# Performance work log

Measured on AMD Instinct MI355X. Metric: run time of the kernel, lower is better.

Reference implementation:

```python
"""Hybrid autoregressive decoder trunk of DEPTH layers.
Each layer: RMSNorm -> one combined input projection whose columns are split between
  (a) Mamba-2 SSD head group (z gate, x/B/C with depthwise causal conv, dt; chunked SSD scan; gated RMSNorm)
  (b) multi-scale causal pooling head group (4 channel groups, trailing means over 2/4/8/16 positions minus the token,
      per-group linear map, per-channel scale)
-> concatenation over head groups -> one output projection -> residual add;
RMSNorm -> gated MLP with a width-3 causal depthwise conv between up-projection and activation -> residual add;
per-layer input embedding p[i] projected to D_MODEL, times a sigmoid gate from the normalised residual -> residual add.
Final RMSNorm.
Inputs: x (BATCH, SEQ, D_MODEL), p (DEPTH, BATCH, SEQ, D_PLE), per-layer parameters stacked on a leading DEPTH axis.
Output: (BATCH, SEQ, D_MODEL).
"""
import math
import jax, jax.numpy as jnp
from jax import lax

D_MODEL = 1024
BATCH = 2
SEQ = 16384
DEPTH = 4

D_PLE = 256
SSD_WIDTH = 512
SSD_HEAD_DIM = 64
SSD_HEADS = SSD_WIDTH // SSD_HEAD_DIM
SSD_GROUPS = 2
SSD_STATE = 128
SSD_CONV = 4
SSD_CHUNK = 128
SSD_XBC = SSD_WIDTH + 2 * SSD_GROUPS * SSD_STATE
POOL_WINDOWS = (2, 4, 8, 16)
POOL_WIDTH = D_MODEL - SSD_WIDTH
POOL_GROUP = POOL_WIDTH // len(POOL_WINDOWS)
D_MIX = SSD_WIDTH + POOL_WIDTH
D_IN_PROJ = SSD_WIDTH + SSD_XBC + SSD_HEADS + POOL_WIDTH
D_FF = 2816
FFN_CONV = 3
EPS = 1e-6


def rmsnorm(x, g):
    xf = x.astype(jnp.float32)
    y = xf * lax.rsqrt(jnp.mean(xf * xf, axis=-1, keepdims=True) + EPS)
    return (y * g.astype(jnp.float32)).astype(x.dtype)


def causal_dwconv(x, w, b):
    k_taps = w.shape[0]
    s = x.shape[1]
    xp = jnp.pad(x, ((0, 0), (k_taps - 1, 0), (0, 0)))
    out = b + xp[:, 0:s] * w[0]
    for k in range(1, k_taps):
        out = out + xp[:, k:k + s] * w[k]
    return out


def segsum_exp(a):
    q = a.shape[-1]
    cs = jnp.cumsum(a, axis=-1)
    diff = cs[..., :, None] - cs[..., None, :]
    mask = jnp.tril(jnp.ones((q, q), dtype=bool))
    return jnp.exp(jnp.where(mask, diff, -jnp.inf))


def ssd_scan(x, dt, A, B, C):
    b, l, h, p = x.shape
    g, n = B.shape[-2:]
    e = h // g
    q = SSD_CHUNK
    c = l // q
    X = (x * dt[..., None]).reshape(b, c, q, g, e, p)
    a = (dt * A).reshape(b, c, q, g, e).transpose(0, 3, 4, 1, 2)
    Bc = B.reshape(b, c, q, g, n)
    Cc = C.reshape(b, c, q, g, n)
    a_cs = jnp.cumsum(a, axis=-1)
    CB = jnp.einsum('bclgn,bcsgn->bgcls', Cc, Bc)
    M = CB[:, :, None] * segsum_exp(a)
    y_diag = jnp.einsum('bgecls,bcsgep->bclgep', M, X)
    decay_states = jnp.exp(a_cs[..., -1:] - a_cs).transpose(0, 3, 4, 1, 2)
    states = jnp.einsum('bclgn,bclgep->bcgepn', Bc, X * decay_states[..., None])
    chunk_decay = jnp.exp(a_cs[..., -1])

    def step(s, inp):
        dec, st = inp
        return s * dec[..., None, None] + st, s

    init = jnp.zeros((b, g, e, p, n), jnp.float32)
    _, prev = lax.scan(step, init, (jnp.moveaxis(chunk_decay, -1, 0), jnp.moveaxis(states, 1, 0)))
    y_off = jnp.einsum('bclgn,cbgepn->bclgep', Cc, prev) * jnp.exp(a_cs).transpose(0, 3, 4, 1, 2)[..., None]
    return (y_diag + y_off).reshape(b, l, h, p)


def ssd_branch(z, xbc, dt_raw, conv_w, conv_b, dt_bias, a_log, d_skip, norm_g):
    b, s, _ = z.shape
    f32 = jnp.float32
    xbc = jax.nn.silu(causal_dwconv(xbc, conv_w, conv_b))
    xs, Bm, Cm = jnp.split(xbc, [SSD_WIDTH, SSD_WIDTH + SSD_GROUPS * SSD_STATE], axis=-1)
    dt = jax.nn.softplus(dt_raw.astype(f32) + dt_bias.astype(f32))
    A = -jnp.exp(a_log.astype(f32))
    xh = xs.astype(f32).reshape(b, s, SSD_HEADS, SSD_HEAD_DIM)
    y = ssd_scan(xh, dt, A,
                 Bm.astype(f32).reshape(b, s, SSD_GROUPS, SSD_STATE),
                 Cm.astype(f32).reshape(b, s, SSD_GROUPS, SSD_STATE))
    y = y + xh * d_skip.astype(f32)[:, None]
    y = y.reshape(b, s, SSD_WIDTH) * jax.nn.silu(z.astype(f32))
    gs = SSD_WIDTH // SSD_GROUPS
    y = rmsnorm(y.reshape(b, s, SSD_GROUPS, gs), norm_g.reshape(SSD_GROUPS, gs))
    return y.reshape(b, s, SSD_WIDTH).astype(z.dtype)


def pool_branch(u, pool_w, pool_scale):
    b, s, _ = u.shape
    f32 = jnp.float32
    uf = u.astype(f32).reshape(b, s, len(POOL_WINDOWS), POOL_GROUP)
    cs = jnp.cumsum(uf, axis=1)
    pos = jnp.arange(1, s + 1, dtype=f32)
    outs = []
    for gi, w in enumerate(POOL_WINDOWS):
        c = cs[:, :, gi]
        lag = jnp.pad(c, ((0, 0), (w, 0), (0, 0)))[:, :s]
        mean = (c - lag) / jnp.minimum(pos, float(w))[:, None]
        outs.append(mean - uf[:, :, gi])
    pooled = jnp.stack(outs, axis=2)
    mixed = jnp.einsum('bsgc,gcd->bsgd', pooled, pool_w.astype(f32))
    return (mixed.reshape(b, s, POOL_WIDTH) * pool_scale.astype(f32)).astype(u.dtype)


def conv_ffn(h, w_up, conv_w, conv_b, w_down):
    up = causal_dwconv(h @ w_up, conv_w, conv_b)
    gate, val = jnp.split(up, 2, axis=-1)
    return (jax.nn.gelu(gate) * val) @ w_down


def setup_inputs(seed: int = 0) -> dict:
    key = jax.random.key(seed)
    ks = jax.random.split(key, 24)
    f32 = jnp.float32
    L = DEPTH

    def nrm(k, shape, scale):
        return jax.random.normal(k, shape, f32) * scale

    def gain(k, shape):
        return 1.0 + 0.02 * jax.random.normal(k, shape, f32)

    dt0 = jnp.exp(jax.random.uniform(ks[5], (L, SSD_HEADS), f32, math.log(1e-3), math.log(1e-1)))
    return {
        'x': jax.random.normal(ks[0], (BATCH, SEQ, D_MODEL), f32),
        'p': jax.random.normal(ks[1], (DEPTH, BATCH, SEQ, D_PLE), f32),
        'mix_norm_g': gain(ks[2], (L, D_MODEL)),
        'w_in': nrm(ks[3], (L, D_MODEL, D_IN_PROJ), D_MODEL ** -0.5),
        'ssd_conv_w': nrm(ks[4], (L, SSD_CONV, SSD_XBC), SSD_CONV ** -0.5),
        'ssd_conv_b': nrm(ks[6], (L, SSD_XBC), 0.02),
        'ssd_dt_bias': dt0 + jnp.log(-jnp.expm1(-dt0)),
        'ssd_a_log': jnp.log(jax.random.uniform(ks[7], (L, SSD_HEADS), f32, 1.0, 16.0)),
        'ssd_d': gain(ks[8], (L, SSD_HEADS)),
        'ssd_norm_g': gain(ks[9], (L, SSD_WIDTH)),
        'pool_w': nrm(ks[10], (L, len(POOL_WINDOWS), POOL_GROUP, POOL_GROUP), POOL_GROUP ** -0.5),
        'pool_scale': gain(ks[11], (L, POOL_WIDTH)),
        'w_out': nrm(ks[12], (L, D_MIX, D_MODEL), D_MIX ** -0.5),
        'ffn_norm_g': gain(ks[13], (L, D_MODEL)),
        'ffn_w_up': nrm(ks[14], (L, D_MODEL, 2 * D_FF), D_MODEL ** -0.5),
        'ffn_conv_w': nrm(ks[15], (L, FFN_CONV, 2 * D_FF), FFN_CONV ** -0.5),
        'ffn_conv_b': nrm(ks[16], (L, 2 * D_FF), 0.02),
        'ffn_w_down': nrm(ks[17], (L, D_FF, D_MODEL), D_FF ** -0.5),
        'ple_norm_g': gain(ks[18], (L, D_MODEL)),
        'ple_w_gate': nrm(ks[19], (L, D_MODEL, D_MODEL), D_MODEL ** -0.5),
        'ple_w_proj': nrm(ks[20], (L, D_PLE, D_MODEL), D_PLE ** -0.5),
        'final_norm_g': gain(ks[21], (D_MODEL,)),
    }


def reference(x, p, mix_norm_g, w_in, ssd_conv_w, ssd_conv_b, ssd_dt_bias, ssd_a_log, ssd_d, ssd_norm_g,
              pool_w, pool_scale, w_out, ffn_norm_g, ffn_w_up, ffn_conv_w, ffn_conv_b, ffn_w_down,
              ple_norm_g, ple_w_gate, ple_w_proj, final_norm_g):
    h = x
    splits = [SSD_WIDTH, SSD_WIDTH + SSD_XBC, SSD_WIDTH + SSD_XBC + SSD_HEADS]
    for i in range(DEPTH):
        proj = rmsnorm(h, mix_norm_g[i]) @ w_in[i]
        z, xbc, dt_raw, u = jnp.split(proj, splits, axis=-1)
        y_ssd = ssd_branch(z, xbc, dt_raw, ssd_conv_w[i], ssd_conv_b[i], ssd_dt_bias[i],
                           ssd_a_log[i], ssd_d[i], ssd_norm_g[i])
        y_pool = pool_branch(u, pool_w[i], pool_scale[i])
        h = h + jnp.concatenate([y_ssd, y_pool], axis=-1) @ w_out[i]
        h = h + conv_ffn(rmsnorm(h, ffn_norm_g[i]), ffn_w_up[i], ffn_conv_w[i], ffn_conv_b[i], ffn_w_down[i])
        h = h + (p[i] @ ple_w_proj[i]) * jax.nn.sigmoid(rmsnorm(h, ple_norm_g[i]) @ ple_w_gate[i])
    return rmsnorm(h, final_norm_g)
```

## Files before the change

### kernel.hip

```cpp
#include <hip/hip_runtime.h>
#include <hip/hip_cooperative_groups.h>
#include <cstdio>
#include <cstdint>
namespace cg = cooperative_groups;
namespace pg8 {
#define PG8_LAS __attribute__((address_space(3)))
typedef unsigned short bf16_t;
typedef short bf16x8 __attribute__((ext_vector_type(8)));
typedef float f32x4 __attribute__((ext_vector_type(4)));
typedef unsigned u32x4 __attribute__((ext_vector_type(4)));
constexpr int BM = 256, BK = 64, HALF = 128, HTB = HALF * BK * 2  , STAGE_BYTES = 8 * HTB, NXCD = 8, WGM = 8;

__host__ __device__ __forceinline__ int lds_byte(int r, int c) { const int st = (r >> 4) * 2 + (c >> 5), rr = r & 15, cc = c & 31, ob = rr * 64 + cc * 2; return st * 1024 + (ob ^ (((ob >> 9) & 1) << 5)); }
__host__ __device__ __forceinline__ void stage_rc(int b, int& R, int& C) { const int st = b / 1024, sb = b % 1024, swz = sb ^ (((sb >> 9) & 1) << 5); R = (st >> 1) * 16 + swz / 64; C = (st & 1) * 32 + (swz % 64) / 2; }
__host__ __device__ __forceinline__ int perm32(int rho) { const int n = rho >> 4, i = rho & 15; return 8 * (i >> 2) + 4 * n + (i & 3); }

struct Unit { int pm, pn; };
struct Gemm { const bf16_t* A; const bf16_t* Bt; int M, N, K; };

struct StaticOrder {
    int nM, nN, nwg, G, c;
    __host__ __device__ void init(int M, int N, int G_, int c_) { nM = M / BM; nN = N / BM; nwg = nM * nN; G = G_; c = c_; }
    __host__ __device__ bool next(int i, Unit& u) const {
        const long L = (long)i * G + c; if (L >= nwg) return false;
// ... 363 lines not shown
        tr_item(W, ldw, WT, Kd, 64 * kb, 32 * nb, sc0, ks, ns, scr, lane);
    }
    __syncthreads();
    for (int job = bid; job < NL * 64; job += G) {
        const int l = job >> 6, gi = (job >> 4) & 3, nc = job & 15;
        LAS float* pwl = (LAS float*)lds;
        const float* pw = P.pool_w + (size_t)(l * 4 + gi) * 128 * 128; const float* sc = P.pool_scale + l * 512 + gi * 128;
        for (int i = tid; i < 4096; i += 512) { f32x4 v = *(const f32x4*)(pw + 4 * i); const f32x4 s4 = *(const f32x4*)(sc + ((4 * i) & 127)); v = v * s4; *(LAS f32x4*)(pwl + 4 * i) = v; }
        __syncthreads();
        const int n = nc * 64 + lane, cg = wave;
        const float* wo = P.w_out + (size_t)l * 1024 * 1024 + (size_t)(512 + gi * 128) * 1024 + n;
        float a[16];
#pragma unroll
        for (int jj = 0; jj < 16; ++jj) a[jj] = 0.f;
#pragma unroll 2
        for (int d4 = 0; d4 < 32; ++d4) {
            const float w0 = wo[(size_t)(4 * d4) * 1024], w1 = wo[(size_t)(4 * d4 + 1) * 1024], w2 = wo[(size_t)(4 * d4 + 2) * 1024], w3 = wo[(size_t)(4 * d4 + 3) * 1024];
#pragma unroll
            for (int jj = 0; jj < 16; ++jj) { const f32x4 p4 = *(const LAS f32x4*)(pwl + (cg * 16 + jj) * 128 + 4 * d4); a[jj] += (p4.x * w0 + p4.y * w1) + (p4.z * w2 + p4.w * w3); }
        }
        u32x4 o0, o1; o0.x = cvt_pk_bf16(a[0], a[1]); o0.y = cvt_pk_bf16(a[2], a[3]); o0.z = cvt_pk_bf16(a[4], a[5]); o0.w = cvt_pk_bf16(a[6], a[7]);
        o1.x = cvt_pk_bf16(a[8], a[9]); o1.y = cvt_pk_bf16(a[10], a[11]); o1.z = cvt_pk_bf16(a[12], a[13]); o1.w = cvt_pk_bf16(a[14], a[15]);
        bf16_t* dst = wt + (size_t)l * WLAYER + WOUT + (size_t)n * 1024 + 512 + gi * 128 + cg * 16;
        *(u32x4*)dst = o0; *(u32x4*)(dst + 8) = o1;
        __syncthreads();
    }
    for (int idx = bid * 512 + tid; idx < NL * 16 * 1024; idx += G * 512) {
        const int l = idx >> 14, j = (idx >> 10) & 15, k = idx & 1023;
        const float v = j < 8 ? P.w_in[(size_t)l * 1024 * 2056 + (size_t)k * 2056 + 1536 + j] * P.mix_g[l * 1024 + k] : 0.f;
        wt[(size_t)l * WLAYER + WDT + j * 1024 + k] = f2bf(v);
    }
    {
        const f32x4* ps = (const f32x4*)P.p; bf16_t* pb = (bf16_t*)P.out; const int NT = G * 512; constexpr int NV = NL * T * DPLE / 4;
        for (int idx = bid * 512 + tid; idx < NV; idx += 8 * NT) {
            f32x4 v[8];
#pragma unroll
            for (int k = 0; k < 8; ++k) if (idx + k * NT < NV) v[k] = __builtin_nontemporal_load(ps + idx + k * NT);
#pragma unroll
            for (int k = 0; k < 8; ++k) if (idx + k * NT < NV) { u32x2 w; w.x = cvt_pk_bf16(v[k].x, v[k].y); w.y = cvt_pk_bf16(v[k].z, v[k].w); *(u32x2*)(pb + (size_t)(idx + k * NT) * 4) = w; }
        }
    }
    bf16_t* hb0 = (bf16_t*)(P.ws + OFF_HB0); float* ss0 = (float*)(P.ws + OFF_SS);
    for (int row = gw; row < T; row += NGW) {
        const f32x4* xr = (const f32x4*)(P.x + (size_t)row * D) + lane; float s = 0.f;
#pragma unroll
        for (int j = 0; j < 4; ++j) { const f32x4 v = xr[64 * j]; s += (v.x * v.x + v.y * v.y) + (v.z * v.z + v.w * v.w);
            u32x2 w; w.x = cvt_pk_bf16(v.x, v.y); w.y = cvt_pk_bf16(v.z, v.w); *(u32x2*)(hb0 + (size_t)row * D + 4 * lane + 256 * j) = w; }
        s = wave_sum(s);
        if (lane < 16) ss0[(size_t)row * 16 + lane] = lane == 0 ? s : 0.f;
    }
}

#define MFMA32(a, b, c) __builtin_amdgcn_mfma_f32_32x32x16_bf16((a), (b), (c), 0, 0, 0)
__device__ __forceinline__ void conv_load(const bf16_t* proj, long row0, int tl0, bool seqstart, int pcol, unsigned (&v)[11]) {
#pragma unroll
    for (int i = 0; i < 11; ++i) { const int tl = tl0 - 3 + i; v[i] = (tl >= 0 || !seqstart) ? *(const unsigned*)(proj + (size_t)(row0 + tl) * NPROJ + pcol) : 0u; }
}
__device__ __forceinline__ void conv_apply(const unsigned (&v)[11], const float* cw, const float* cb, int xch, float (&o0)[8], float (&o1)[8]) {
    const f32x2 w0 = *(const f32x2*)(cw + xch), w1 = *(const f32x2*)(cw + 1024 + xch), w2 = *(const f32x2*)(cw + 2048 + xch), w3 = *(const f32x2*)(cw + 3072 + xch), bb = *(const f32x2*)(cb + xch);
#pragma unroll
    for (int i = 0; i < 8; ++i) {
        const float a = bb.x + w0.x * bf_lo(v[i]) + w1.x * bf_lo(v[i + 1]) + w2.x * bf_lo(v[i + 2]) + w3.x * bf_lo(v[i + 3]);
        const float b = bb.y + w0.y * bf_hi(v[i]) + w1.y * bf_hi(v[i + 1]) + w2.y * bf_hi(v[i + 2]) + w3.y * bf_hi(v[i + 3]);
        o0[i] = silu_f(a); o1[i] = silu_f(b); }
}
__device__ __forceinline__ float chunk_cumsum(LAS float* dtT, LAS float* acs, int wave, int lane, float Ah) {
    float last = 0.f;
    if (wave < 4) {
        const float a0 = dtT[wave * 128 + 2 * lane] * Ah, a1 = dtT[wave * 128 + 2 * lane + 1] * Ah; float v = a0 + a1;
#pragma unroll
        for (int o = 1; o < 64; o <<= 1) { const float t = __shfl_up(v, o); if (lane >= o) v += t; }
        acs[wave * 128 + 2 * lane] = v - a1; acs[wave * 128 + 2 * lane + 1] = v;
        last = __shfl(v, 63);
    }
    return last;
}
struct SsdCtx { const bf16_t* proj; const bf16_t* hb; const float* ss; const bf16_t* wdt; const float* cw; const float* cb; const float* dt_bias; const float* a_log; const float* d_skip; const float* norm_g;
                bf16_t* states; float* dtbuf; float* cdecay; bf16_t* mix; const bf16_t* pwt; };

__device__ __forceinline__ void ssd_s1_job(const SsdCtx& C, LAS unsigned char* lds, int b, int c, int g) {
    int tid_ = threadIdx.x; asm volatile("" : "+v"(tid_)); const int tid = tid_, lane = tid & 63, wave = tid >> 6;
    LAS bf16_t* XdT = (LAS bf16_t*)lds; LAS bf16_t* BT = (LAS bf16_t*)(lds + 256 * PIT * 2);
    LAS float* dtT = (LAS float*)(lds + 139264); LAS float* acs = dtT + 512;
    const long row0 = (long)b * SEQ + c * 128;
    {
        pg8::f32x4 acc = {0.f, 0.f, 0.f, 0.f};
        const bf16_t* ar = C.hb + (size_t)(row0 + 16 * wave + (lane & 15)) * D + 8 * (lane >> 4);
        const bf16_t* br = C.wdt + (size_t)(lane & 15) * D + 8 * (lane >> 4);
#pragma unroll 1
        for (int kb = 0; kb < 4; ++kb) {
            bf16x8 a[8], bb[8];
#pragma unroll
            for (int i = 0; i < 8; ++i) { a[i] = __builtin_nontemporal_load((const bf16x8*)(ar + 256 * kb + 32 * i)); bb[i] = *(const bf16x8*)(br + 256 * kb + 32 * i); }
#pragma unroll
            for (int i = 0; i < 8; ++i) acc = __builtin_amdgcn_mfma_f32_16x16x32_bf16(a[i], bb[i], acc, 0, 0, 0);
        }
        const int head = lane & 15;
        if (head >= 4 * g && head < 4 * g + 4) {
            const float bias = C.dt_bias[head];
#pragma unroll
            for (int rg = 0; rg < 4; ++rg) { const int tok = 16 * wave + 4 * (lane >> 4) + rg; const float rs = row_rstd(C.ss, (int)(row0 + tok));
                const float dt = softplus_f(acc[rg] * rs + bias); dtT[(head - 4 * g) * 128 + tok] = dt; C.dtbuf[(size_t)(row0 + tok) * 8 + head] = dt; } }
    }
    __syncthreads();
    {
        const float Ah = wave < 4 ? -__expf(C.a_log[4 * g + wave]) : 0.f;
        const float last = chunk_cumsum(dtT, acs, wave, lane, Ah);
        if (wave < 4 && lane == 0) C.cdecay[(size_t)(b * 128 + c) * 8 + 4 * g + wave] = __expf(last);
    }
    __syncthreads();
#pragma unroll 1
    for (int bt = 0; bt < 2; ++bt) {
        unsigned v[3][11];
#pragma unroll
        for (int k = 0; k < 3; ++k) { const int idx = tid + 512 * (3 * bt + k), cp = idx % 192, r = idx / 192; const int xch = cp < 128 ? g * 256 + 2 * cp : 512 + g * 128 + 2 * (cp - 128);
            conv_load(C.proj, row0, 8 * r, c == 0, 512 + xch, v[k]); }
#pragma unroll
        for (int k = 0; k < 3; ++k) { const int idx = tid + 512 * (3 * bt + k), cp = idx % 192, r = idx / 192; const bool isx = cp < 128;
            const int xch = isx ? g * 256 + 2 * cp : 512 + g * 128 + 2 * (cp - 128);
            float o0[8], o1[8];
            conv_apply(v[k], C.cw, C.cb, xch, o0, o1);
            if (isx) { const int hh = cp >> 5; const float al = acs[hh * 128 + 127];
#pragma unroll
                for (int i = 0; i < 8; ++i) { const float sc = dtT[hh * 128 + 8 * r + i] * __expf(al - acs[hh * 128 + 8 * r + i]); o0[i] *= sc; o1[i] *= sc; } }
            LAS bf16_t* dst = isx ? XdT + (2 * cp) * PIT + 8 * r : BT + (2 * (cp - 128)) * PIT + 8 * r;
            u32x4 w0, w1; w0.x = cvt_pk_bf16(o0[0], o0[1]); w0.y = cvt_pk_bf16(o0[2], o0[3]); w0.z = cvt_pk_bf16(o0[4], o0[5]); w0.w = cvt_pk_bf16(o0[6], o0[7]);
            w1.x = cvt_pk_bf16(o1[0], o1[1]); w1.y = cvt_pk_bf16(o1[2], o1[3]); w1.z = cvt_pk_bf16(o1[4], o1[5]); w1.w = cvt_pk_bf16(o1[6], o1[7]);
            *(LAS u32x4*)dst = w0; *(LAS u32x4*)(dst + PIT) = w1; }
    }
    __syncthreads();
    {
        const int hh = wave >> 1, nh = wave & 1, r = lane & 31, hq = lane >> 5;
        f32x16 acc[2][2];
#pragma unroll
        for (int i = 0; i < 2; ++i)
#pragma unroll
            for (int j = 0; j < 2; ++j)
#pragma unroll
                for (int e = 0; e < 16; ++e) acc[i][j][e] = 0.f;
#pragma unroll 2
        for (int ks = 0; ks < 8; ++ks) {
            bf16x8 a[2], bb[2];
#pragma unroll
            for (int i = 0; i < 2; ++i) { a[i] = *(const LAS bf16x8*)(XdT + (64 * hh + 32 * i + r) * PIT + 16 * ks + 8 * hq); bb[i] = *(const LAS bf16x8*)(BT + (64 * nh + 32 * i + r) * PIT + 16 * ks + 8 * hq); }
#pragma unroll
            for (int i = 0; i < 2; ++i)
#pragma unroll
                for (int j = 0; j < 2; ++j) acc[i][j] = MFMA32(a[i], bb[j], acc[i][j]);
        }
        bf16_t* st = C.states + ((size_t)(b * 128 + c) * 8 + 4 * g + hh) * 64 * 128;
#pragma unroll
        for (int i = 0; i < 2; ++i)
#pragma unroll
            for (int j = 0; j < 2; ++j)
#pragma unroll
                for (int e = 0; e < 16; ++e) { const int p = 32 * i + (e & 3) + 8 * (e >> 2) + 4 * hq, n = 64 * nh + 32 * j + r; st[p * 128 + n] = f2bf(acc[i][j][e]); }
    }
    __syncthreads();
}

template <int W> __device__ __forceinline__ void pool_fill(const bf16_t* proj, long row0, bool seqstart, int gi, bf16_t* mix, int tid) {
    const int cp = tid & 63, run = tid >> 6, pcol = 1536 + gi * 128 + 2 * cp;
    float u0[31], u1[31];
#pragma unroll
    for (int i = 0; i < 31; ++i) { const int tl = 16 * run - 15 + i; const unsigned v = (tl >= 0 || !seqstart) ? *(const unsigned*)(proj + (size_t)(row0 + tl) * NPROJ + pcol) : 0u; u0[i] = bf_lo(v); u1[i] = bf_hi(v); }
    float s0 = 0.f, s1 = 0.f;
#pragma unroll
    for (int j = 1; j < W; ++j) { s0 += u0[15 - j]; s1 += u1[15 - j]; }
#pragma unroll
    for (int i = 0; i < 16; ++i) {
        s0 += u0[15 + i]; s1 += u1[15 + i];
        const int tl = 16 * run + i; const float dv = seqstart ? (float)(tl + 1 < W ? tl + 1 : W) : (float)W; const float inv = 1.f / dv;
        *(unsigned*)(mix + (size_t)(row0 + tl) * D + 512 + gi * 128 + 2 * cp) = cvt_pk_bf16(s0 * inv - u0[15 + i], s1 * inv - u1[15 + i]);
        s0 -= u0[15 + i - (W - 1)]; s1 -= u1[15 + i - (W - 1)];
    }
}
__device__ __forceinline__ void pool_job(const SsdCtx& C, int tb) {
    int tid_ = threadIdx.x; asm volatile("" : "+v"(tid_)); const int tid = tid_;
    const long row0 = (long)tb * 128; const bool seqstart = (tb & 127) == 0;
    pool_fill<2>(C.proj, row0, seqstart, 0, C.mix, tid); pool_fill<4>(C.proj, row0, seqstart, 1, C.mix, tid);
    pool_fill<8>(C.proj, row0, seqstart, 2, C.mix, tid); pool_fill<16>(C.proj, row0, seqstart, 3, C.mix, tid);
}

__device__ __forceinline__ void scan_phase(bf16_t* states, const float* cdecay, int G, int bid) {
    int tid_ = threadIdx.x; asm volatile("" : "+v"(tid_));
    for (int idx = bid * 512 + tid_; idx < 2 * 8 * 64 * 128; idx += G * 512) {
        const int n = idx & 127, p = (idx >> 7) & 63, h = (idx >> 13) & 7, b = idx >> 16;
        bf16_t* sp = states + ((size_t)b * 128 * 8 + h) * 8192 + p * 128 + n; const float* dp = cdecay + (size_t)b * 128 * 8 + h;
        float s = 0.f;
        for (int c0 = 0; c0 < 128; c0 += 16) {
            float v[16], d[16];
#pragma unroll
            for (int i = 0; i < 16; ++i) { v[i] = bf2f(sp[(size_t)(c0 + i) * 8 * 8192]); d[i] = dp[(c0 + i) * 8]; }
#pragma unroll
            for (int i = 0; i < 16; ++i) { sp[(size_t)(c0 + i) * 8 * 8192] = f2bf(s); s = s * d[i] + v[i]; }
        }
    }
}
__device__ __forceinline__ void ssd_s3_job(const SsdCtx& C, LAS unsigned char* lds, int b, int c, int g) {
    int tid_ = threadIdx.x; asm volatile("" : "+v"(tid_)); const int tid = tid_, lane = tid & 63, wave = tid >> 6;
    LAS bf16_t* Cn = (LAS bf16_t*)lds; LAS bf16_t* CBm = (LAS bf16_t*)(lds + 128 * PIT * 2); LAS bf16_t* Bn = (LAS bf16_t*)(lds + 256 * PIT * 2); LAS bf16_t* XT = Bn;
    LAS float* dtT = (LAS float*)(lds + 139264); LAS float* acs = dtT + 512; LAS float* red = dtT + 1024;
    const long row0 = (long)b * SEQ + c * 128;
    { const int tok = tid >> 2, hh = tid & 3; dtT[hh * 128 + tok] = C.dtbuf[(size_t)(row0 + tok) * 8 + 4 * g + hh]; }
    __syncthreads();
    { const float Ah = wave < 4 ? -__expf(C.a_log[4 * g + wave]) : 0.f; (void)chunk_cumsum(dtT, acs, wave, lane, Ah); }
    {
        unsigned v[4][11];
#pragma unroll
        for (int k = 0; k < 4; ++k) { const int idx = tid + 512 * k, cp = idx & 127, r = idx >> 7; const int xch = cp < 64 ? 512 + g * 128 + 2 * cp : 768 + g * 128 + 2 * (cp - 64);
            conv_load(C.proj, row0, 8 * r, c == 0, 512 + xch, v[k]); }
#pragma unroll
        for (int k = 0; k < 4; ++k) { const int idx = tid + 512 * k, cp = idx & 127, r = idx >> 7; const bool isB = cp < 64;
            const int xch = isB ? 512 + g * 128 + 2 * cp : 768 + g * 128 + 2 * (cp - 64);
            float o0[8], o1[8];
            conv_apply(v[k], C.cw, C.cb, xch, o0, o1);
            LAS bf16_t* dst = (isB ? Bn + 2 * cp : Cn + 2 * (cp - 64)) + (8 * r) * PIT;
#pragma unroll
            for (int i = 0; i < 8; ++i) *(LAS unsigned*)(dst + i * PIT) = cvt_pk_bf16(o0[i], o1[i]); }
    }
    unsigned vx[4][11];
#pragma unroll
    for (int k = 0; k < 4; ++k) { const int idx = tid + 512 * k, cp = idx & 127, r = idx >> 7; conv_load(C.proj, row0, 8 * r, c == 0, 512 + g * 256 + 2 * cp, vx[k]); }
    __syncthreads();
    {
        const int mi = wave >> 1, r = lane & 31, hq = lane >> 5;
        f32x16 acc[2];
#pragma unroll
        for (int j = 0; j < 2; ++j)
#pragma unroll
            for (int e = 0; e < 16; ++e) acc[j][e] = 0.f;
#pragma unroll 2
        for (int ks = 0; ks < 8; ++ks) {
            const bf16x8 a = *(const LAS bf16x8*)(Cn + (32 * mi + r) * PIT + 16 * ks + 8 * hq);
#pragma unroll
            for (int j = 0; j < 2; ++j) { const int ni = 2 * (wave & 1) + j; const bf16x8 bb = *(const LAS bf16x8*)(Bn + (32 * ni + r) * PIT + 16 * ks + 8 * hq); acc[j] = MFMA32(a, bb, acc[j]); }
        }
#pragma unroll
        for (int j = 0; j < 2; ++j) { const int ni = 2 * (wave & 1) + j;
#pragma unroll
            for (int e = 0; e < 16; ++e) { const int l = 32 * mi + (e & 3) + 8 * (e >> 2) + 4 * hq; CBm[l * PIT + 32 * ni + r] = f2bf(acc[j][e]); } }
    }
    __syncthreads();
#pragma unroll
    for (int k = 0; k < 4; ++k) { const int idx = tid + 512 * k, cp = idx & 127, r = idx >> 7; const int xch = g * 256 + 2 * cp;
        float o0[8], o1[8];
        conv_apply(vx[k], C.cw, C.cb, xch, o0, o1);
        LAS bf16_t* dst = XT + (2 * cp) * PIT + 8 * r;
        u32x4 w0, w1; w0.x = cvt_pk_bf16(o0[0], o0[1]); w0.y = cvt_pk_bf16(o0[2], o0[3]); w0.z = cvt_pk_bf16(o0[4], o0[5]); w0.w = cvt_pk_bf16(o0[6], o0[7]);
        w1.x = cvt_pk_bf16(o1[0], o1[1]); w1.y = cvt_pk_bf16(o1[2], o1[3]); w1.z = cvt_pk_bf16(o1[4], o1[5]); w1.w = cvt_pk_bf16(o1[6], o1[7]);
        *(LAS u32x4*)dst = w0; *(LAS u32x4*)(dst + PIT) = w1; }
    __syncthreads();
    const int hh = wave >> 1, lh = wave & 1, r = lane & 31, hq = lane >> 5, h = 4 * g + hh;
    f32x16 acc[2][2];
#pragma unroll
    for (int i = 0; i < 2; ++i)
#pragma unroll
        for (int j = 0; j < 2; ++j)
#pragma unroll
            for (int e = 0; e < 16; ++e) acc[i][j][e] = 0.f;
    constexpr int ZP = 264;
    LAS bf16_t* zbuf = (LAS bf16_t*)lds;
    u32x4 zr[8];
#pragma unroll
    for (int k = 0; k < 8; ++k) { const int pc = tid + 512 * k, zrow = pc >> 5, c16 = pc & 31; zr[k] = *(const u32x4*)(C.proj + (size_t)(row0 + zrow) * NPROJ + g * 256 + c16 * 8); }
    {
        const bf16_t* pv = C.states + ((size_t)(b * 128 + c) * 8 + h) * 64 * 128;
        bf16x8 pa[8][2];
#pragma unroll
        for (int ks = 0; ks < 8; ++ks)
#pragma unroll
            for (int i = 0; i < 2; ++i) pa[ks][i] = *(const bf16x8*)(pv + (32 * i + r) * 128 + 16 * ks + 8 * hq);
#pragma unroll
        for (int ks = 0; ks < 8; ++ks) {
            bf16x8 bb[2];
#pragma unroll
            for (int i = 0; i < 2; ++i) bb[i] = *(const LAS bf16x8*)(Cn + (64 * lh + 32 * i + r) * PIT + 16 * ks + 8 * hq);
#pragma unroll
            for (int i = 0; i < 2; ++i)
#pragma unroll
                for (int j = 0; j < 2; ++j) acc[i][j] = MFMA32(pa[ks][i], bb[j], acc[i][j]);
        }
#pragma unroll
        for (int j = 0; j < 2; ++j) { const float el = __expf(acs[hh * 128 + 64 * lh + 32 * j + r]);
#pragma unroll
            for (int i = 0; i < 2; ++i)
#pragma unroll
                for (int e = 0; e < 16; ++e) acc[i][j][e] *= el; }
    }
#pragma unroll
    for (int li = 0; li < 2; ++li) {
        const int l = 64 * lh + 32 * li + r; const float al = acs[hh * 128 + l];
        const int nks = 4 * lh + 2 * li + 2;
        for (int ks = 0; ks < nks; ++ks) {
            const int s0 = 16 * ks + 8 * hq;
            const u32x4 cb = *(const LAS u32x4*)(CBm + l * PIT + s0);
            const f32x4 as0 = *(const LAS f32x4*)(acs + hh * 128 + s0), as1 = *(const LAS f32x4*)(acs + hh * 128 + s0 + 4);
            const f32x4 d0 = *(const LAS f32x4*)(dtT + hh * 128 + s0), d1 = *(const LAS f32x4*)(dtT + hh * 128 + s0 + 4);
            float m[8];
            m[0] = bf_lo(cb.x) * __expf(al - as0[0]) * d0[0]; m[1] = bf_hi(cb.x) * __expf(al - as0[1]) * d0[1];
            m[2] = bf_lo(cb.y) * __expf(al - as0[2]) * d0[2]; m[3] = bf_hi(cb.y) * __expf(al - as0[3]) * d0[3];
            m[4] = bf_lo(cb.z) * __expf(al - as1[0]) * d1[0]; m[5] = bf_hi(cb.z) * __expf(al - as1[1]) * d1[1];
            m[6] = bf_lo(cb.w) * __expf(al - as1[2]) * d1[2]; m[7] = bf_hi(cb.w) * __expf(al - as1[3]) * d1[3];
#pragma unroll
            for (int j = 0; j < 8; ++j) m[j] = (s0 + j <= l) ? m[j] : 0.f;
            u32x4 mw; mw.x = cvt_pk_bf16(m[0], m[1]); mw.y = cvt_pk_bf16(m[2], m[3]); mw.z = cvt_pk_bf16(m[4], m[5]); mw.w = cvt_pk_bf16(m[6], m[7]);
            const bf16x8 mf = __builtin_bit_cast(bf16x8, mw);
#pragma unroll
            for (int pi = 0; pi < 2; ++pi) { const bf16x8 a = *(const LAS bf16x8*)(XT + (64 * hh + 32 * pi + r) * PIT + s0); acc[pi][li] = MFMA32(a, mf, acc[pi][li]); }
        }
    }
    __syncthreads();
#pragma unroll
    for (int k = 0; k < 8; ++k) { const int pc = tid + 512 * k, zrow = pc >> 5, c16 = pc & 31; *(LAS u32x4*)(zbuf + zrow * ZP + c16 * 8) = zr[k]; }
    __syncthreads();
    const float Dh = C.d_skip[h];
    float sq[2] = {0.f, 0.f};
#pragma unroll
    for (int li = 0; li < 2; ++li) { const int l = 64 * lh + 32 * li + r;
#pragma unroll
        for (int pi = 0; pi < 2; ++pi)
#pragma unroll
            for (int e4 = 0; e4 < 4; ++e4) { const int p0 = 32 * pi + 8 * e4 + 4 * hq;
                const u32x2 zz = *(const LAS u32x2*)(zbuf + l * ZP + hh * 64 + p0);
                const float zf[4] = {bf_lo(zz.x), bf_hi(zz.x), bf_lo(zz.y), bf_hi(zz.y)};
#pragma unroll
                for (int k = 0; k < 4; ++k) { const float xs = bf2f(XT[(64 * hh + p0 + k) * PIT + l]); float y = acc[pi][li][4 * e4 + k] + xs * Dh; y *= silu_f(zf[k]); acc[pi][li][4 * e4 + k] = y; sq[li] += y * y; } }
        sq[li] += __shfl_xor(sq[li], 32);
        if (hq == 0) red[hh * 128 + l] = sq[li]; }
    __syncthreads();
#pragma unroll
    for (int li = 0; li < 2; ++li) { const int l = 64 * lh + 32 * li + r;
        const float rstd = rsqrtf((red[l] + red[128 + l] + red[256 + l] + red[384 + l]) * (1.f / 256.f) + EPS);
#pragma unroll
        for (int pi = 0; pi < 2; ++pi)
#pragma unroll
            for (int e4 = 0; e4 < 4; ++e4) { const int p0 = 32 * pi + 8 * e4 + 4 * hq, ch = g * 256 + hh * 64 + p0;
                const f32x4 ng = *(const f32x4*)(C.norm_g + ch);
                u32x2 w; w.x = cvt_pk_bf16(acc[pi][li][4 * e4] * rstd * ng[0], acc[pi][li][4 * e4 + 1] * rstd * ng[1]); w.y = cvt_pk_bf16(acc[pi][li][4 * e4 + 2] * rstd * ng[2], acc[pi][li][4 * e4 + 3] * rstd * ng[3]);
                *(LAS u32x2*)(zbuf + l * ZP + hh * 64 + p0) = w; } }
    __syncthreads();
#pragma unroll
    for (int k = 0; k < 8; ++k) { const int pc = tid + 512 * k, zrow = pc >> 5, c16 = pc & 31; *(u32x4*)(C.mix + (size_t)(row0 + zrow) * D + g * 256 + c16 * 8) = *(const LAS u32x4*)(zbuf + zrow * ZP + c16 * 8); }
    __syncthreads();
}

// ... 77 lines not shown
        const unsigned old = xb_add(&bar[XB_XSUB(b.x)], 1u);
        const unsigned gen = old / nloc;
        if (old + 1u == (gen + 1u) * nloc) {
            __builtin_amdgcn_fence(__ATOMIC_RELEASE, "agent");
            asm volatile("s_waitcnt vmcnt(0)" ::: "memory");
            const unsigned og = xb_add(&bar[XB_TOP], 1u);
            const unsigned tg = og / nx;
            if (og + 1u == (tg + 1u) * nx) xb_add(&bar[XB_TOPGEN], 1u);
            else XB_SPIN(xb_ld(&bar[XB_TOPGEN]) == tg, bar);
            __builtin_amdgcn_fence(__ATOMIC_ACQUIRE, "agent");
            xb_add(&bar[XB_XGEN(b.x)], 1u);
            asm volatile("s_waitcnt vmcnt(0)" ::: "memory");
        } else {
            XB_SPIN(xb_ld(&bar[XB_XGEN(b.x)]) == gen, bar);
            __builtin_amdgcn_fence(__ATOMIC_ACQUIRE, "agent");
            asm volatile("s_waitcnt vmcnt(0)" ::: "memory");
        }
    }
    __syncthreads();
}


__global__ __launch_bounds__(512, 2) void hymba_fwd(Params P) {
    extern __shared__ __attribute__((aligned(16))) unsigned char shm[];
    LAS unsigned char* lds = (LAS unsigned char*)shm;
    cg::grid_group grid = cg::this_grid();
    const int G = (int)gridDim.x, bid = (int)blockIdx.x;
    bf16_t* hbuf[2] = {(bf16_t*)(P.ws + OFF_HB0), (bf16_t*)(P.ws + OFF_HB1)};
    float* ssbuf[2] = {(float*)(P.ws + OFF_SS), (float*)(P.ws + OFF_SS) + (size_t)T * 16};
    bf16_t* wt = (bf16_t*)(P.ws + OFF_WT);
    bf16_t* proj = (bf16_t*)(P.ws + OFF_R); bf16_t* act = proj; bf16_t* states = (bf16_t*)(P.ws + OFF_ST);
    bf16_t* mix = (bf16_t*)(P.ws + OFF_MIX); bf16_t* qb = mix; float* head = (float*)(P.ws + OFF_MIX); float* tail = (float*)(P.ws + OFF_TAIL);
    bf16_t* pball = (bf16_t*)P.out;
    float* dtbuf = (float*)(P.ws + OFF_DT); float* cdecay = (float*)(P.ws + OFF_CD);
    pg8::StaticOrder S;
    volatile LAS unsigned* xst = (volatile LAS unsigned*)(lds + LDS_BYTES - 16);
    if (threadIdx.x == 0) { xst[0] = 0u; xst[1] = 0u; }
    __syncthreads();
    const XcdBarrier xb = xcd_barrier_post((unsigned*)(P.ws + OFF_BAR), xst);

    phase0(P, lds, G, bid);
    grid.sync();
    int cur = 0;
#pragma unroll 1
    for (int l = 0; l < NL; ++l) {
        const bf16_t* wl = wt + (size_t)l * WLAYER;
        bf16_t* hb = cur ? hbuf[1] : hbuf[0]; bf16_t* hbn = cur ? hbuf[0] : hbuf[1];
        float* ss = cur ? ssbuf[1] : ssbuf[0]; float* ssn = cur ? ssbuf[0] : ssbuf[1];
        { RsOrder<false> SR; SR.init(T, NPROJ, G, bid); SR.ss = ss; SR.rsbuf = (LAS float*)(lds + 139264); SR.cw = nullptr; SR.cb = nullptr; SR.pbuf = nullptr; SR.na = 0;
          EpiIn E{proj, (const LAS float*)(lds + 139264), 0}; pg8::gemm_phase<EpiIn, RsOrder<false>, true, true>(lds, pg8::Gemm{hb, wl + WIN, T, NPROJ, D}, SR, E); }
        xcd_barrier(xb);
        SsdCtx C{proj, hb, ss, wl + WDT, P.conv_w + (size_t)l * 4 * 1024, P.conv_b + (size_t)l * 1024, P.dt_bias + l * 8, P.a_log + l * 8, P.d_skip + l * 8, P.norm_g + l * 512,
                 states, dtbuf, cdecay, mix, wl + WPOOL};
        for (int job = bid; job < 512 + 256; job += G) {
            if (job < 512) ssd_s1_job(C, lds, job >> 8, (job >> 1) & 127, job & 1);
            else pool_job(C, job - 512);
        }
        xcd_barrier(xb);
        scan_phase(states, cdecay, G, bid);
        xcd_barrier(xb);
        for (int job = bid; job < 512; job += G) ssd_s3_job(C, lds, job >> 8, (job >> 1) & 127, job & 1);
        xcd_barrier(xb);
        { S.init(T, D, G, bid); EpiRes<false> E{hb, hb, ss, nullptr, nullptr}; pg8::gemm_phase<EpiRes<false>, pg8::StaticOrder, true, true>(lds, pg8::Gemm{mix, wl + WOUT, T, D, D}, S, E); }
        xcd_barrier(xb);
        { RsOrder<true> SU; SU.init(T, DUP, G, bid); SU.ss = ss; SU.rsbuf = (LAS float*)(lds + 139264); SU.cw = P.fconv_w + (size_t)l * 3 * DUP; SU.cb = P.fconv_b + (size_t)l * DUP; SU.pbuf = (LAS float*)(lds + 131072); SU.na = 0;
          EpiUp E{act, (const LAS float*)(lds + 139264), (const LAS float*)(lds + 131072), head, tail, 0}; pg8::gemm_phase<EpiUp, RsOrder<true>, true, true>(lds, pg8::Gemm{hb, wl + WUP, T, DUP, D}, SU, E); }
        xcd_barrier(xb);
        fixup_phase(P, l, act, head, tail, G, bid);
        xcd_barrier(xb);
        { S.init(T, D, G, bid); EpiRes<false> E{hb, hb, ss, nullptr, nullptr}; pg8::gemm_phase<EpiRes<false>, pg8::StaticOrder, true, true>(lds, pg8::Gemm{act, wl + WDOWN, T, D, DFF}, S, E); }
        { S.init(T, D, G, bid); EpiQ E{qb}; pg8::gemm_phase<EpiQ, pg8::StaticOrder, true, true>(lds, pg8::Gemm{pball + (size_t)l * T * DPLE, wl + WPLE, T, D, DPLE}, S, E); }
        xcd_barrier(xb);
        { S.init(T, D, G, bid); EpiRes<true> E{hb, hbn, ssn, ss, qb}; pg8::gemm_phase<EpiRes<true>, pg8::StaticOrder, true, true>(lds, pg8::Gemm{hb, wl + WGATE, T, D, D}, S, E); }
        xcd_barrier(xb);
        cur ^= 1;
    }
    {
        const int lane = threadIdx.x & 63, wave = threadIdx.x >> 6;
        const float* ss = cur ? ssbuf[1] : ssbuf[0]; const bf16_t* hb = cur ? hbuf[1] : hbuf[0];
        for (int row = bid * 8 + wave; row < T; row += G * 8) {
            const float rs = row_rstd(ss, row); const u32x2* hr = (const u32x2*)(hb + (size_t)row * D) + lane; f32x4* xr = (f32x4*)(P.out + (size_t)row * D) + lane; const f32x4* gr = (const f32x4*)P.final_g + lane;
#pragma unroll
            for (int j = 0; j < 4; ++j) { const u32x2 hh = hr[64 * j]; const f32x4 gg = gr[64 * j]; f32x4 v = {bf_lo(hh.x), bf_hi(hh.x), bf_lo(hh.y), bf_hi(hh.y)}; v = v * rs * gg; xr[64 * j] = v; }
        }
    }
}

extern "C" void kernel_launch(void* const* d_in, const int* in_sizes, int n_in, void* d_out, int out_size, void* d_ws, size_t ws_size, hipStream_t stream) {
    static int grid = 0;
    if (grid == 0) {
        if (n_in != 22 || ws_size < WS_END) { fprintf(stderr, "kernel_launch: unexpected inputs (n_in %d, ws %zu, need %zu)\n", n_in, ws_size, (size_t)WS_END); grid = -1; return; }
        int dev = 0, cus = 0, per_cu = 0;
        (void)hipGetDevice(&dev); (void)hipDeviceGetAttribute(&cus, hipDeviceAttributeMultiprocessorCount, dev);
        if (hipFuncSetAttribute((const void*)hymba_fwd, hipFuncAttributeMaxDynamicSharedMemorySize, LDS_BYTES) != hipSuccess) { fprintf(stderr, "kernel_launch: hipFuncSetAttribute failed\n"); grid = -1; return; }
        if (hipOccupancyMaxActiveBlocksPerMultiprocessor(&per_cu, (const void*)hymba_fwd, 512, LDS_BYTES) != hipSuccess || per_cu < 1) { fprintf(stderr, "kernel_launch: occupancy query says %d blocks per CU\n", per_cu); per_cu = 1; }
        (void)hipGetLastError();
        grid = cus;
    }
    if (grid < 0) return;
    Params p{};
    const float** pp = (const float**)&p;
    for (int i = 0; i < 22; ++i) pp[i] = (const float*)d_in[i];
    p.out = (float*)d_out; p.ws = (unsigned char*)d_ws;
    if (hipMemsetAsync((char*)d_ws + OFF_BAR, 0, 16384, stream) != hipSuccess) { fprintf(stderr, "kernel_launch: memset failed\n"); return; }
    void* args[] = {&p};
    hipError_t e = hipLaunchCooperativeKernel((const void*)hymba_fwd, dim3(grid), dim3(512), args, LDS_BYTES, stream);
    if (e != hipSuccess) fprintf(stderr, "cooperative launch failed: %s (grid %d)\n", hipGetErrorString(e), grid);
}
```

Before: 4.782 ms.

## Merge SSD stage-1 group jobs per chunk and stage states through LDS

Stage-1 SSD work now handles both head groups of a chunk in one job. The dt projection GEMM is computed once for all 8 heads instead of twice, and pool jobs run in a separate loop. Chunk states are staged through LDS and written out with coalesced 16-byte stores instead of scattered 2-byte stores. The conv path preloads its weights with the inputs and uses a packed exp2/rcp SiLU, and the C*state MFMA k-indexing plus an unroll pragma are adjusted. Fewer, larger jobs can leave some blocks idle and lower load balance across the grid.

```diff
diff --git a/kernel.hip b/kernel.hip
--- a/kernel.hip
+++ b/kernel.hip
@@ -439,17 +439,25 @@
 }
 
 #define MFMA32(a, b, c) __builtin_amdgcn_mfma_f32_32x32x16_bf16((a), (b), (c), 0, 0, 0)
-__device__ __forceinline__ void conv_load(const bf16_t* proj, long row0, int tl0, bool seqstart, int pcol, unsigned (&v)[11]) {
-#pragma unroll
-    for (int i = 0; i < 11; ++i) { const int tl = tl0 - 3 + i; v[i] = (tl >= 0 || !seqstart) ? *(const unsigned*)(proj + (size_t)(row0 + tl) * NPROJ + pcol) : 0u; }
-}
-__device__ __forceinline__ void conv_apply(const unsigned (&v)[11], const float* cw, const float* cb, int xch, float (&o0)[8], float (&o1)[8]) {
-    const f32x2 w0 = *(const f32x2*)(cw + xch), w1 = *(const f32x2*)(cw + 1024 + xch), w2 = *(const f32x2*)(cw + 2048 + xch), w3 = *(const f32x2*)(cw + 3072 + xch), bb = *(const f32x2*)(cb + xch);
+struct ConvIn { unsigned v[11]; f32x2 w0, w1, w2, w3, bb; };
+__device__ __forceinline__ void conv_load(const bf16_t* proj, long row0, int tl0, bool seqstart, int pcol, const float* cw, const float* cb, int xch, ConvIn& ci) {
+#pragma unroll
+    for (int i = 0; i < 11; ++i) { const int tl = tl0 - 3 + i; ci.v[i] = (tl >= 0 || !seqstart) ? *(const unsigned*)(proj + (size_t)(row0 + tl) * NPROJ + pcol) : 0u; }
+    ci.w0 = *(const f32x2*)(cw + xch); ci.w1 = *(const f32x2*)(cw + 1024 + xch); ci.w2 = *(const f32x2*)(cw + 2048 + xch); ci.w3 = *(const f32x2*)(cw + 3072 + xch); ci.bb = *(const f32x2*)(cb + xch);
+}
+__device__ __forceinline__ f32x2 silu2(f32x2 v) {
+    const f32x2 a = v * (-1.4426950409f); f32x2 e; e.x = __builtin_amdgcn_exp2f(a.x); e.y = __builtin_amdgcn_exp2f(a.y);
+    const f32x2 d = e + 1.0f; f32x2 r; r.x = __builtin_amdgcn_rcpf(d.x); r.y = __builtin_amdgcn_rcpf(d.y);
+    return v * r;
+}
+__device__ __forceinline__ void conv_apply(const ConvIn& ci, float (&o0)[8], float (&o1)[8]) {
+    f32x2 x[11];
+#pragma unroll
+    for (int i = 0; i < 11; ++i) { x[i].x = bf_lo(ci.v[i]); x[i].y = bf_hi(ci.v[i]); }
 #pragma unroll
     for (int i = 0; i < 8; ++i) {
-        const float a = bb.x + w0.x * bf_lo(v[i]) + w1.x * bf_lo(v[i + 1]) + w2.x * bf_lo(v[i + 2]) + w3.x * bf_lo(v[i + 3]);
-        const float b = bb.y + w0.y * bf_hi(v[i]) + w1.y * bf_hi(v[i + 1]) + w2.y * bf_hi(v[i + 2]) + w3.y * bf_hi(v[i + 3]);
-        o0[i] = silu_f(a); o1[i] = silu_f(b); }
+        const f32x2 a = ci.w3 * x[i + 3] + (ci.w2 * x[i + 2] + (ci.w1 * x[i + 1] + (ci.w0 * x[i] + ci.bb)));
+        const f32x2 sv = silu2(a); o0[i] = sv.x; o1[i] = sv.y; }
 }
 __device__ __forceinline__ float chunk_cumsum(LAS float* dtT, LAS float* acs, int wave, int lane, float Ah) {
     float last = 0.f;
@@ -465,85 +473,92 @@
 struct SsdCtx { const bf16_t* proj; const bf16_t* hb; const float* ss; const bf16_t* wdt; const float* cw; const float* cb; const float* dt_bias; const float* a_log; const float* d_skip; const float* norm_g;
                 bf16_t* states; float* dtbuf; float* cdecay; bf16_t* mix; const bf16_t* pwt; };
 
-__device__ __forceinline__ void ssd_s1_job(const SsdCtx& C, LAS unsigned char* lds, int b, int c, int g) {
+__device__ __forceinline__ void ssd_s1_chunk(const SsdCtx& C, LAS unsigned char* lds, int b, int c) {
     int tid_ = threadIdx.x; asm volatile("" : "+v"(tid_)); const int tid = tid_, lane = tid & 63, wave = tid >> 6;
     LAS bf16_t* XdT = (LAS bf16_t*)lds; LAS bf16_t* BT = (LAS bf16_t*)(lds + 256 * PIT * 2);
-    LAS float* dtT = (LAS float*)(lds + 139264); LAS float* acs = dtT + 512;
+    LAS float* dt8 = (LAS float*)(lds + 139264); LAS float* acs = dt8 + 1024;
     const long row0 = (long)b * SEQ + c * 128;
     {
         pg8::f32x4 acc = {0.f, 0.f, 0.f, 0.f};
         const bf16_t* ar = C.hb + (size_t)(row0 + 16 * wave + (lane & 15)) * D + 8 * (lane >> 4);
         const bf16_t* br = C.wdt + (size_t)(lane & 15) * D + 8 * (lane >> 4);
 #pragma unroll 1
-        for (int kb = 0; kb < 4; ++kb) {
-            bf16x8 a[8], bb[8];
-#pragma unroll
-            for (int i = 0; i < 8; ++i) { a[i] = __builtin_nontemporal_load((const bf16x8*)(ar + 256 * kb + 32 * i)); bb[i] = *(const bf16x8*)(br + 256 * kb + 32 * i); }
-#pragma unroll
-            for (int i = 0; i < 8; ++i) acc = __builtin_amdgcn_mfma_f32_16x16x32_bf16(a[i], bb[i], acc, 0, 0, 0);
+        for (int kb = 0; kb < 2; ++kb) {
+            bf16x8 a[16], bb[16];
+#pragma unroll
+            for (int i = 0; i < 16; ++i) { a[i] = *(const bf16x8*)(ar + 512 * kb + 32 * i); bb[i] = *(const bf16x8*)(br + 512 * kb + 32 * i); }
+#pragma unroll
+            for (int i = 0; i < 16; ++i) acc = __builtin_amdgcn_mfma_f32_16x16x32_bf16(a[i], bb[i], acc, 0, 0, 0);
         }
         const int head = lane & 15;
-        if (head >= 4 * g && head < 4 * g + 4) {
+        if (head < 8) {
             const float bias = C.dt_bias[head];
 #pragma unroll
             for (int rg = 0; rg < 4; ++rg) { const int tok = 16 * wave + 4 * (lane >> 4) + rg; const float rs = row_rstd(C.ss, (int)(row0 + tok));
-                const float dt = softplus_f(acc[rg] * rs + bias); dtT[(head - 4 * g) * 128 + tok] = dt; C.dtbuf[(size_t)(row0 + tok) * 8 + head] = dt; } }
-    }
-    __syncthreads();
-    {
-        const float Ah = wave < 4 ? -__expf(C.a_log[4 * g + wave]) : 0.f;
-        const float last = chunk_cumsum(dtT, acs, wave, lane, Ah);
-        if (wave < 4 && lane == 0) C.cdecay[(size_t)(b * 128 + c) * 8 + 4 * g + wave] = __expf(last);
+                const float dt = softplus_f(acc[rg] * rs + bias); dt8[head * 128 + tok] = dt; C.dtbuf[(size_t)(row0 + tok) * 8 + head] = dt; } }
     }
     __syncthreads();
 #pragma unroll 1
-    for (int bt = 0; bt < 2; ++bt) {
-        unsigned v[3][11];
-#pragma unroll
-        for (int k = 0; k < 3; ++k) { const int idx = tid + 512 * (3 * bt + k), cp = idx % 192, r = idx / 192; const int xch = cp < 128 ? g * 256 + 2 * cp : 512 + g * 128 + 2 * (cp - 128);
-            conv_load(C.proj, row0, 8 * r, c == 0, 512 + xch, v[k]); }
-#pragma unroll
-        for (int k = 0; k < 3; ++k) { const int idx = tid + 512 * (3 * bt + k), cp = idx % 192, r = idx / 192; const bool isx = cp < 128;
-            const int xch = isx ? g * 256 + 2 * cp : 512 + g * 128 + 2 * (cp - 128);
-            float o0[8], o1[8];
-            conv_apply(v[k], C.cw, C.cb, xch, o0, o1);
-            if (isx) { const int hh = cp >> 5; const float al = acs[hh * 128 + 127];
-#pragma unroll
-                for (int i = 0; i < 8; ++i) { const float sc = dtT[hh * 128 + 8 * r + i] * __expf(al - acs[hh * 128 + 8 * r + i]); o0[i] *= sc; o1[i] *= sc; } }
-            LAS bf16_t* dst = isx ? XdT + (2 * cp) * PIT + 8 * r : BT + (2 * (cp - 128)) * PIT + 8 * r;
-            u32x4 w0, w1; w0.x = cvt_pk_bf16(o0[0], o0[1]); w0.y = cvt_pk_bf16(o0[2], o0[3]); w0.z = cvt_pk_bf16(o0[4], o0[5]); w0.w = cvt_pk_bf16(o0[6], o0[7]);
-            w1.x = cvt_pk_bf16(o1[0], o1[1]); w1.y = cvt_pk_bf16(o1[2], o1[3]); w1.z = cvt_pk_bf16(o1[4], o1[5]); w1.w = cvt_pk_bf16(o1[6], o1[7]);
-            *(LAS u32x4*)dst = w0; *(LAS u32x4*)(dst + PIT) = w1; }
-    }
-    __syncthreads();
-    {
-        const int hh = wave >> 1, nh = wave & 1, r = lane & 31, hq = lane >> 5;
-        f32x16 acc[2][2];
-#pragma unroll
-        for (int i = 0; i < 2; ++i)
-#pragma unroll
-            for (int j = 0; j < 2; ++j)
-#pragma unroll
-                for (int e = 0; e < 16; ++e) acc[i][j][e] = 0.f;
+    for (int g = 0; g < 2; ++g) {
+        LAS float* dtT = dt8 + g * 512;
+        {
+            const float Ah = wave < 4 ? -__expf(C.a_log[4 * g + wave]) : 0.f;
+            const float last = chunk_cumsum(dtT, acs, wave, lane, Ah);
+            if (wave < 4 && lane == 0) C.cdecay[(size_t)(b * 128 + c) * 8 + 4 * g + wave] = __expf(last);
+        }
+        __syncthreads();
+#pragma unroll 1
+        for (int bt = 0; bt < 2; ++bt) {
+            ConvIn v[3];
+#pragma unroll
+            for (int k = 0; k < 3; ++k) { const int idx = tid + 512 * (3 * bt + k), cp = idx % 192, r = idx / 192; const int xch = cp < 128 ? g * 256 + 2 * cp : 512 + g * 128 + 2 * (cp - 128);
+                conv_load(C.proj, row0, 8 * r, c == 0, 512 + xch, C.cw, C.cb, xch, v[k]); }
+#pragma unroll
+            for (int k = 0; k < 3; ++k) { const int idx = tid + 512 * (3 * bt + k), cp = idx % 192, r = idx / 192; const bool isx = cp < 128;
+                float o0[8], o1[8];
+                conv_apply(v[k], o0, o1);
+                if (isx) { const int hh = cp >> 5; const float al = acs[hh * 128 + 127];
+#pragma unroll
+                    for (int i = 0; i < 8; ++i) { const float sc = dtT[hh * 128 + 8 * r + i] * __expf(al - acs[hh * 128 + 8 * r + i]); o0[i] *= sc; o1[i] *= sc; } }
+                LAS bf16_t* dst = isx ? XdT + (2 * cp) * PIT + 8 * r : BT + (2 * (cp - 128)) * PIT + 8 * r;
+                u32x4 w0, w1; w0.x = cvt_pk_bf16(o0[0], o0[1]); w0.y = cvt_pk_bf16(o0[2], o0[3]); w0.z = cvt_pk_bf16(o0[4], o0[5]); w0.w = cvt_pk_bf16(o0[6], o0[7]);
+                w1.x = cvt_pk_bf16(o1[0], o1[1]); w1.y = cvt_pk_bf16(o1[2], o1[3]); w1.z = cvt_pk_bf16(o1[4], o1[5]); w1.w = cvt_pk_bf16(o1[6], o1[7]);
+                *(LAS u32x4*)dst = w0; *(LAS u32x4*)(dst + PIT) = w1; }
+        }
+        __syncthreads();
+        {
+            const int hh = wave >> 1, nh = wave & 1, r = lane & 31, hq = lane >> 5;
+            f32x16 acc[2][2];
+#pragma unroll
+            for (int i = 0; i < 2; ++i)
+#pragma unroll
+                for (int j = 0; j < 2; ++j)
+#pragma unroll
+                    for (int e = 0; e < 16; ++e) acc[i][j][e] = 0.f;
 #pragma unroll 2
-        for (int ks = 0; ks < 8; ++ks) {
-            bf16x8 a[2], bb[2];
-#pragma unroll
-            for (int i = 0; i < 2; ++i) { a[i] = *(const LAS bf16x8*)(XdT + (64 * hh + 32 * i + r) * PIT + 16 * ks + 8 * hq); bb[i] = *(const LAS bf16x8*)(BT + (64 * nh + 32 * i + r) * PIT + 16 * ks + 8 * hq); }
+            for (int ks = 0; ks < 8; ++ks) {
+                bf16x8 a[2], bb[2];
+#pragma unroll
+                for (int i = 0; i < 2; ++i) { a[i] = *(const LAS bf16x8*)(XdT + (64 * hh + 32 * i + r) * PIT + 16 * ks + 8 * hq); bb[i] = *(const LAS bf16x8*)(BT + (64 * nh + 32 * i + r) * PIT + 16 * ks + 8 * hq); }
+#pragma unroll
+                for (int i = 0; i < 2; ++i)
+#pragma unroll
+                    for (int j = 0; j < 2; ++j) acc[i][j] = MFMA32(a[i], bb[j], acc[i][j]);
+            }
+            __syncthreads();
 #pragma unroll
             for (int i = 0; i < 2; ++i)
 #pragma unroll
-                for (int j = 0; j < 2; ++j) acc[i][j] = MFMA32(a[i], bb[j], acc[i][j]);
-        }
-        bf16_t* st = C.states + ((size_t)(b * 128 + c) * 8 + 4 * g + hh) * 64 * 128;
-#pragma unroll
-        for (int i = 0; i < 2; ++i)
-#pragma unroll
-            for (int j = 0; j < 2; ++j)
-#pragma unroll
-                for (int e = 0; e < 16; ++e) { const int p = 32 * i + (e & 3) + 8 * (e >> 2) + 4 * hq, n = 64 * nh + 32 * j + r; st[p * 128 + n] = f2bf(acc[i][j][e]); }
-    }
-    __syncthreads();
+                for (int j = 0; j < 2; ++j)
+#pragma unroll
+                    for (int e = 0; e < 16; ++e) { const int p = 32 * i + (e & 3) + 8 * (e >> 2) + 4 * hq, n = 64 * nh + 32 * j + r; XdT[(64 * hh + p) * PIT + n] = f2bf(acc[i][j][e]); }
+            __syncthreads();
+            bf16_t* st = C.states + ((size_t)(b * 128 + c) * 8 + 4 * g) * 64 * 128;
+#pragma unroll
+            for (int k = 0; k < 8; ++k) { const int pc = tid + 512 * k, row = pc >> 4, c16 = pc & 15; *(u32x4*)(st + (size_t)row * 128 + c16 * 8) = *(const LAS u32x4*)(XdT + row * PIT + c16 * 8); }
+        }
+        __syncthreads();
+    }
 }
 
 template <int W> __device__ __forceinline__ void pool_fill(const bf16_t* proj, long row0, bool seqstart, int gi, bf16_t* mix, int tid) {
@@ -593,22 +608,22 @@
     __syncthreads();
     { const float Ah = wave < 4 ? -__expf(C.a_log[4 * g + wave]) : 0.f; (void)chunk_cumsum(dtT, acs, wave, lane, Ah); }
     {
-        unsigned v[4][11];
+        ConvIn v[4];
 #pragma unroll
         for (int k = 0; k < 4; ++k) { const int idx = tid + 512 * k, cp = idx & 127, r = idx >> 7; const int xch = cp < 64 ? 512 + g * 128 + 2 * cp : 768 + g * 128 + 2 * (cp - 64);
-            conv_load(C.proj, row0, 8 * r, c == 0, 512 + xch, v[k]); }
+            conv_load(C.proj, row0, 8 * r, c == 0, 512 + xch, C.cw, C.cb, xch, v[k]); }
 #pragma unroll
         for (int k = 0; k < 4; ++k) { const int idx = tid + 512 * k, cp = idx & 127, r = idx >> 7; const bool isB = cp < 64;
             const int xch = isB ? 512 + g * 128 + 2 * cp : 768 + g * 128 + 2 * (cp - 64);
             float o0[8], o1[8];
-            conv_apply(v[k], C.cw, C.cb, xch, o0, o1);
+            conv_apply(v[k], o0, o1);
             LAS bf16_t* dst = (isB ? Bn + 2 * cp : Cn + 2 * (cp - 64)) + (8 * r) * PIT;
 #pragma unroll
             for (int i = 0; i < 8; ++i) *(LAS unsigned*)(dst + i * PIT) = cvt_pk_bf16(o0[i], o1[i]); }
     }
-    unsigned vx[4][11];
-#pragma unroll
-    for (int k = 0; k < 4; ++k) { const int idx = tid + 512 * k, cp = idx & 127, r = idx >> 7; conv_load(C.proj, row0, 8 * r, c == 0, 512 + g * 256 + 2 * cp, vx[k]); }
+    ConvIn vx[4];
+#pragma unroll
+    for (int k = 0; k < 4; ++k) { const int idx = tid + 512 * k, cp = idx & 127, r = idx >> 7; conv_load(C.proj, row0, 8 * r, c == 0, 512 + g * 256 + 2 * cp, C.cw, C.cb, g * 256 + 2 * cp, vx[k]); }
     __syncthreads();
     {
         const int mi = wave >> 1, r = lane & 31, hq = lane >> 5;
@@ -632,7 +647,7 @@
 #pragma unroll
     for (int k = 0; k < 4; ++k) { const int idx = tid + 512 * k, cp = idx & 127, r = idx >> 7; const int xch = g * 256 + 2 * cp;
         float o0[8], o1[8];
-        conv_apply(vx[k], C.cw, C.cb, xch, o0, o1);
+        conv_apply(vx[k], o0, o1);
         LAS bf16_t* dst = XT + (2 * cp) * PIT + 8 * r;
         u32x4 w0, w1; w0.x = cvt_pk_bf16(o0[0], o0[1]); w0.y = cvt_pk_bf16(o0[2], o0[3]); w0.z = cvt_pk_bf16(o0[4], o0[5]); w0.w = cvt_pk_bf16(o0[6], o0[7]);
         w1.x = cvt_pk_bf16(o1[0], o1[1]); w1.y = cvt_pk_bf16(o1[2], o1[3]); w1.z = cvt_pk_bf16(o1[4], o1[5]); w1.w = cvt_pk_bf16(o1[6], o1[7]);
@@ -657,12 +672,12 @@
 #pragma unroll
         for (int ks = 0; ks < 8; ++ks)
 #pragma unroll
-            for (int i = 0; i < 2; ++i) pa[ks][i] = *(const bf16x8*)(pv + (32 * i + r) * 128 + 16 * ks + 8 * hq);
+            for (int i = 0; i < 2; ++i) pa[ks][i] = *(const bf16x8*)(pv + (32 * i + r) * 128 + 64 * hq + 8 * ks);
 #pragma unroll
         for (int ks = 0; ks < 8; ++ks) {
             bf16x8 bb[2];
 #pragma unroll
-            for (int i = 0; i < 2; ++i) bb[i] = *(const LAS bf16x8*)(Cn + (64 * lh + 32 * i + r) * PIT + 16 * ks + 8 * hq);
+            for (int i = 0; i < 2; ++i) bb[i] = *(const LAS bf16x8*)(Cn + (64 * lh + 32 * i + r) * PIT + 64 * hq + 8 * ks);
 #pragma unroll
             for (int i = 0; i < 2; ++i)
 #pragma unroll
@@ -679,6 +694,7 @@
     for (int li = 0; li < 2; ++li) {
         const int l = 64 * lh + 32 * li + r; const float al = acs[hh * 128 + l];
         const int nks = 4 * lh + 2 * li + 2;
+#pragma unroll 2
         for (int ks = 0; ks < nks; ++ks) {
             const int s0 = 16 * ks + 8 * hq;
             const u32x4 cb = *(const LAS u32x4*)(CBm + l * PIT + s0);
@@ -862,10 +878,8 @@
         xcd_barrier(xb);
         SsdCtx C{proj, hb, ss, wl + WDT, P.conv_w + (size_t)l * 4 * 1024, P.conv_b + (size_t)l * 1024, P.dt_bias + l * 8, P.a_log + l * 8, P.d_skip + l * 8, P.norm_g + l * 512,
                  states, dtbuf, cdecay, mix, wl + WPOOL};
-        for (int job = bid; job < 512 + 256; job += G) {
-            if (job < 512) ssd_s1_job(C, lds, job >> 8, (job >> 1) & 127, job & 1);
-            else pool_job(C, job - 512);
-        }
+        for (int ch = bid; ch < 256; ch += G) ssd_s1_chunk(C, lds, ch >> 7, ch & 127);
+        for (int tb = bid; tb < 256; tb += G) pool_job(C, tb);
         xcd_barrier(xb);
         scan_phase(states, cdecay, G, bid);
         xcd_barrier(xb);
```

Result: no change. 4.732 ms (median of 2 runs) (-1.1%).
